# Performance work log

Hardware: AMD Instinct MI355X
Metric: run time of the kernel (lower is better)

Reference implementation:

```python
"""Hybrid diffusion / flow-matching backbone: one inference step of DEPTH interleaved layers.

Layer i uses token mixer (i mod 4): 0 short gated conv, 1 multi-scale pooling,
2 chunked spatial-gating MLP, 3 bidirectional HGRN2. Each is followed by a gated
ConvFFN. Pre-RMSNorm with adaLN shift/scale/gate, plain residuals, final RMSNorm.

Inputs
  x_prompt  (BATCH, SEQ, D_MODEL)          context tokens of new requests (group i)
  x_sample  (DEC_BATCH, DEC_SEQ, D_MODEL)  noisy latent tokens, flattened GRID_W-wide grid (group ii)
  state_rec (DEC_BATCH, N_HGRN, 2, HGRN_HEADS, HGRN_DK, HGRN_DV) cached final context scan
            states (axis 2: 0 forward, 1 backward) of every HGRN2 layer, PAST_LEN context tokens
  c         (DEC_BATCH, D_MODEL)  conditioning vectors of the latent requests
  c_ctx     (D_MODEL,)            learned constant modulation vector of context tokens
  then the shared weights.
Outputs (tuple)
  y_prompt      (BATCH, SEQ, D_MODEL)
  y_sample      (DEC_BATCH, DEC_SEQ, D_MODEL)
  new_state_rec (BATCH, N_HGRN, 2, HGRN_HEADS, HGRN_DK, HGRN_DV)  same layout as state_rec
"""
import math
import jax, jax.numpy as jnp
from jax import lax

D_MODEL = 1024
BATCH = 16
SEQ = 256
DEPTH = 4
DEC_BATCH = 4
DEC_SEQ = 4096

GRID_W = 64
N_MIXERS = 4
RMS_EPS = 1e-6
CONV_W = 3
POOL_WINDOWS = (2, 4, 8, 16)
POOL_GROUP = D_MODEL // len(POOL_WINDOWS)
SGU_CHUNK = 128
SGU_GROUPS = 8
SGU_DIM = D_MODEL // SGU_GROUPS
HGRN_HEADS = 8
HGRN_DK = D_MODEL // HGRN_HEADS
HGRN_DV = D_MODEL // HGRN_HEADS
HGRN_CHUNK = 32
D_FF = 2816
POS_BASE = 10000.0


def _layers_of(kind):
    return len(range(kind, DEPTH, N_MIXERS))


def rmsnorm(x, g):
    xf = x.astype(jnp.float32)
    y = xf * lax.rsqrt(jnp.mean(xf * xf, axis=-1, keepdims=True) + RMS_EPS)
    return (y * g.astype(jnp.float32)).astype(x.dtype)


def adaln_params(cvec, w, b):
    m = jax.nn.silu(cvec) @ w + b
    return jnp.split(m[:, None, :], 6, axis=-1)


def modulate(h, shift, scale):
    return h * (1.0 + scale) + shift


def dwconv3(h, w):
    hp = jnp.pad(h, ((0, 0), (1, 1), (0, 0)))
    return hp[:, :-2] * w[0] + hp[:, 1:-1] * w[1] + hp[:, 2:] * w[2]


def grid_pos_embed(n_tokens):
    rows = n_tokens // GRID_W
    rr, cc = jnp.meshgrid(jnp.arange(rows, dtype=jnp.float32), jnp.arange(GRID_W, dtype=jnp.float32), indexing='ij')
    rr, cc = rr.reshape(-1, 1), cc.reshape(-1, 1)
    quarter = D_MODEL // 4
    freq = jnp.exp(-math.log(POS_BASE) * jnp.arange(quarter, dtype=jnp.float32) / quarter)
    return jnp.concatenate([jnp.sin(rr * freq), jnp.cos(rr * freq), jnp.sin(cc * freq), jnp.cos(cc * freq)], axis=-1)


def short_conv_mixer(h, w_in, w_dw, w_out):
    bg, cg, xh = jnp.split(h @ w_in, 3, axis=-1)
    return (bg * dwconv3(cg * xh, w_dw)) @ w_out


def pool_mixer(h, w_group, scale):
    B, T, D = h.shape
    hf = h.astype(jnp.float32)
    csum = jnp.concatenate([jnp.zeros((B, 1, D), jnp.float32), jnp.cumsum(hf, axis=1)], axis=1)
    t = jnp.arange(T)
    outs = []
    for g, w in enumerate(POOL_WINDOWS):
        lo = jnp.maximum(t - w // 2, 0)
        hi = jnp.minimum(t + w // 2, T)
        sl = slice(g * POOL_GROUP, (g + 1) * POOL_GROUP)
        cg = csum[:, :, sl]
        mean = (cg[:, hi] - cg[:, lo]) / (hi - lo).astype(jnp.float32)[None, :, None]
        pooled = (mean - hf[:, :, sl]).astype(h.dtype)
        outs.append(pooled @ w_group[g])
    return jnp.concatenate(outs, axis=-1) * scale


def sgu_mixer(h, w_in, norm_g, w_s, b_s, w_out):
    B, T, D = h.shape
    u, v = jnp.split(jax.nn.gelu(h @ w_in), 2, axis=-1)
    v = rmsnorm(v, norm_g).reshape(B, T // SGU_CHUNK, SGU_CHUNK, SGU_GROUPS, SGU_DIM)
    s = jnp.einsum('gpq,bnqgc->bnpgc', w_s, v) + b_s.T[None, None, :, :, None]
    return (u * s.reshape(B, T, D)) @ w_out


def hgrn_lower_bounds(lb_param):
    p = jax.nn.softmax(lb_param.astype(jnp.float32), axis=0)
    return jnp.cumsum(p, axis=0) - p[0:1]


def hgrn_scan(q, k, v, logf, s0):
    B, T, H, _ = q.shape

    def to_chunks(a):
        return a.reshape(B, T // HGRN_CHUNK, HGRN_CHUNK, H, a.shape[-1]).transpose(1, 0, 3, 2, 4)

    mask = jnp.tril(jnp.ones((HGRN_CHUNK, HGRN_CHUNK), dtype=bool))

    def step(S, xs):
        qc, kc, vc, lfc = xs
        bc = jnp.cumsum(lfc, axis=2)
        o_inter = jnp.einsum('bhtd,bhde->bhte', qc * jnp.exp(bc), S)
        diff = bc[:, :, :, None, :] - bc[:, :, None, :, :]
        decay = jnp.where(mask[:, :, None], jnp.exp(jnp.minimum(diff, 0.0)), 0.0)
        scores = jnp.einsum('bhtd,bhtsd,bhsd->bhts', qc, decay, kc)
        o_intra = jnp.einsum('bhts,bhse->bhte', scores, vc)
        last = bc[:, :, -1:, :]
        S_new = jnp.exp(last[:, :, 0])[..., None] * S + jnp.einsum('bhsd,bhse->bhde', kc * jnp.exp(last - bc), vc)
        return S_new, o_inter + o_intra

    s_final, o = lax.scan(step, s0, (to_chunks(q), to_chunks(k), to_chunks(v), to_chunks(logf)))
    o = o.transpose(1, 0, 3, 2, 4).reshape(B, T, H, -1)
    return o, s_final


def hgrn_mixer(h, w_in, lb, norm_g, w_out, s0):
    B, T, D = h.shape
    q, zf, zb, inp, g = jnp.split(h @ w_in, 5, axis=-1)

    def heads(a):
        return a.reshape(B, T, HGRN_HEADS, -1).astype(jnp.float32)

    def gates(z, lb_d):
        lbh = lb_d.reshape(HGRN_HEADS, HGRN_DK)
        logf = jnp.logaddexp(jnp.log(lbh), jnp.log1p(-lbh) + jax.nn.log_sigmoid(z))
        k = (1.0 - lbh) * jax.nn.sigmoid(-z)
        return logf, k

    qh, ih = heads(q), heads(inp)
    lf_f, k_f = gates(heads(zf), lb[0])
    lf_b, k_b = gates(heads(zb), lb[1])
    s0 = s0.astype(jnp.float32)
    o_f, s_f = hgrn_scan(qh, k_f, ih, lf_f, s0[:, 0])
    o_b, s_b = hgrn_scan(qh[:, ::-1], k_b[:, ::-1], ih[:, ::-1], lf_b[:, ::-1], s0[:, 1])
    o = o_f + o_b[:, ::-1]
    o = rmsnorm(o, norm_g.reshape(HGRN_HEADS, HGRN_DV)).astype(h.dtype).reshape(B, T, D)
    return (o * jax.nn.silu(g)) @ w_out, jnp.stack([s_f, s_b], axis=1)


def conv_ffn(h, w_up, w_dw, w_down):
    a, b = jnp.split(dwconv3(h @ w_up, w_dw), 2, axis=-1)
    return (jax.nn.silu(a) * b) @ w_down


def setup_inputs(seed: int = 0) -> dict:
    key = jax.random.key(seed)
    ks = iter(jax.random.split(key, 32))

    def nrm(shape, scale):
        return scale * jax.random.normal(next(ks), shape, jnp.float32)

    n_a, n_b, n_c, n_d = (_layers_of(k) for k in range(N_MIXERS))
    D = D_MODEL
    return {
        'x_prompt': nrm((BATCH, SEQ, D), 1.0),
        'x_sample': nrm((DEC_BATCH, DEC_SEQ, D), 1.0),
        'state_rec': nrm((DEC_BATCH, n_d, 2, HGRN_HEADS, HGRN_DK, HGRN_DV), 0.5),
        'c': nrm((DEC_BATCH, D), 1.0),
        'c_ctx': nrm((D,), 1.0),
        'ada_w': nrm((DEPTH, D, 6 * D), 0.5 * D ** -0.5),
        'ada_b': nrm((DEPTH, 6 * D), 0.01),
        'norm_g': 1.0 + nrm((DEPTH, 2, D), 0.1),
        'final_g': 1.0 + nrm((D,), 0.1),
        'conv_w_in': nrm((n_a, D, 3 * D), D ** -0.5),
        'conv_w_dw': nrm((n_a, CONV_W, D), CONV_W ** -0.5),
        'conv_w_out': nrm((n_a, D, D), D ** -0.5),
        'pool_w': nrm((n_b, len(POOL_WINDOWS), POOL_GROUP, POOL_GROUP), POOL_GROUP ** -0.5),
        'pool_scale': 1.0 + nrm((n_b, D), 0.1),
        'sgu_w_in': nrm((n_c, D, 2 * D), D ** -0.5),
        'sgu_norm_g': 1.0 + nrm((n_c, D), 0.1),
        'sgu_w_s': nrm((n_c, SGU_GROUPS, SGU_CHUNK, SGU_CHUNK), SGU_CHUNK ** -0.5),
        'sgu_b_s': 1.0 + nrm((n_c, SGU_GROUPS, SGU_CHUNK), 0.1),
        'sgu_w_out': nrm((n_c, D, D), D ** -0.5),
        'hgrn_w_in': nrm((n_d, D, 5 * D), D ** -0.5),
        'hgrn_lb': nrm((DEPTH, 2, D), 0.1),
        'hgrn_norm_g': 1.0 + nrm((n_d, D), 0.1),
        'hgrn_w_out': nrm((n_d, D, D), D ** -0.5),
        'ffn_w_up': nrm((DEPTH, D, 2 * D_FF), D ** -0.5),
        'ffn_w_dw': nrm((DEPTH, CONV_W, 2 * D_FF), CONV_W ** -0.5),
        'ffn_w_down': nrm((DEPTH, D_FF, D), D_FF ** -0.5),
    }


def reference(x_prompt, x_sample, state_rec, c, c_ctx, ada_w, ada_b, norm_g, final_g,
              conv_w_in, conv_w_dw, conv_w_out, pool_w, pool_scale,
              sgu_w_in, sgu_norm_g, sgu_w_s, sgu_b_s, sgu_w_out,
              hgrn_w_in, hgrn_lb, hgrn_norm_g, hgrn_w_out,
              ffn_w_up, ffn_w_dw, ffn_w_down):
    xp = x_prompt
    xs = x_sample + grid_pos_embed(x_sample.shape[1]).astype(x_sample.dtype)[None]
    lbs = hgrn_lower_bounds(hgrn_lb)
    ctx_states = []
    for i in range(DEPTH):
        kind, j = i % N_MIXERS, i // N_MIXERS
        mp = adaln_params(c_ctx[None], ada_w[i], ada_b[i])
        ms = adaln_params(c, ada_w[i], ada_b[i])
        hp = modulate(rmsnorm(xp, norm_g[i, 0]), mp[0], mp[1])
        hs = modulate(rmsnorm(xs, norm_g[i, 0]), ms[0], ms[1])
        if kind == 0:
            yp = short_conv_mixer(hp, conv_w_in[j], conv_w_dw[j], conv_w_out[j])
            ys = short_conv_mixer(hs, conv_w_in[j], conv_w_dw[j], conv_w_out[j])
        elif kind == 1:
            yp = pool_mixer(hp, pool_w[j], pool_scale[j])
            ys = pool_mixer(hs, pool_w[j], pool_scale[j])
        elif kind == 2:
            yp = sgu_mixer(hp, sgu_w_in[j], sgu_norm_g[j], sgu_w_s[j], sgu_b_s[j], sgu_w_out[j])
            ys = sgu_mixer(hs, sgu_w_in[j], sgu_norm_g[j], sgu_w_s[j], sgu_b_s[j], sgu_w_out[j])
        else:
            zero_state = jnp.zeros((xp.shape[0], 2, HGRN_HEADS, HGRN_DK, HGRN_DV), jnp.float32)
            yp, sp = hgrn_mixer(hp, hgrn_w_in[j], lbs[i], hgrn_norm_g[j], hgrn_w_out[j], zero_state)
            ys, _ = hgrn_mixer(hs, hgrn_w_in[j], lbs[i], hgrn_norm_g[j], hgrn_w_out[j], state_rec[:, j])
            ctx_states.append(sp)
        xp = xp + mp[2] * yp
        xs = xs + ms[2] * ys
        hp = modulate(rmsnorm(xp, norm_g[i, 1]), mp[3], mp[4])
        hs = modulate(rmsnorm(xs, norm_g[i, 1]), ms[3], ms[4])
        xp = xp + mp[5] * conv_ffn(hp, ffn_w_up[i], ffn_w_dw[i], ffn_w_down[i])
        xs = xs + ms[5] * conv_ffn(hs, ffn_w_up[i], ffn_w_dw[i], ffn_w_down[i])
    new_state_rec = jnp.stack(ctx_states, axis=1)
    y_prompt = rmsnorm(xp, final_g)
    y_sample = rmsnorm(xs, final_g)
    return (y_prompt, y_sample, new_state_rec)
```

## Files before the change

### kernel.hip

```cpp
#include <hip/hip_runtime.h>
#include <hip/hip_cooperative_groups.h>
#include <stdint.h>
#include <stdio.h>
namespace cg = cooperative_groups;

#define DEVINL __device__ __forceinline__
typedef unsigned short bfr;
using bf16x8 = __attribute__((ext_vector_type(8))) short;
using f32x4 = __attribute__((ext_vector_type(4))) float;
using u32x4 = __attribute__((ext_vector_type(4))) unsigned int;

constexpr int DM = 1024;
constexpr int MTOK = 20480;
constexpr int NPROMPT = 4096;
constexpr int DFF = 2816;
constexpr int HALF_FF = 1408;
constexpr float EPS = 1e-6f;

constexpr size_t OFF_MODP = 0;
constexpr size_t OFF_MOD = 7864320;
constexpr size_t OFF_LBS = OFF_MOD + 491520;
constexpr size_t OFF_BAR = OFF_LBS + 8192;
constexpr size_t OFF_WB = 8388608;
constexpr size_t OFF_H = 41943040;
constexpr size_t OFF_BIG = 83886080;
constexpr size_t WS_NEED = OFF_BIG + 251658240ull + 33554432ull + 262144ull;
constexpr size_t WB_IN = 0, WB_OUT = 5242880, WB_UP = 6291456, WB_DOWN = 12058624;

struct Params {
  const float* in[26];
  float* out;
  char* ws;
};

DEVINL int otid() { int t = threadIdx.x; asm volatile("" : "+v"(t)); return t; }
DEVINL int osg(int x) { asm volatile("" : "+s"(x)); return x; }
typedef __bf16 hbf16x2 __attribute__((ext_vector_type(2)));
typedef float hf32x2 __attribute__((ext_vector_type(2)));
DEVINL uint32_t pk2(float a, float b) {
  hf32x2 v = {a, b};
  hbf16x2 r = __builtin_convertvector(v, hbf16x2);
  return __builtin_bit_cast(uint32_t, r);
}
DEVINL bfr f2bf(float f) { return (bfr)(pk2(f, 0.f) & 0xffffu); }
DEVINL float bf2f(bfr h) { return __uint_as_float(((uint32_t)h) << 16); }
DEVINL float frcp(float x) { return __builtin_amdgcn_rcpf(x); }
DEVINL float bflo(uint32_t u) { return __uint_as_float(u << 16); }
DEVINL float bfhi(uint32_t u) { return __uint_as_float(u & 0xffff0000u); }
DEVINL int cond_of(int m) { return m < NPROMPT ? 0 : 1 + ((m - NPROMPT) >> 12); }
DEVINL float silu_f(float x) { return x * frcp(1.f + __expf(-x)); }
DEVINL float gelu_tanh_f(float x) {
  float y = 0.7978845608028654f * (x + 0.044715f * x * x * x);
  float t = 1.f - 2.f * frcp(__expf(2.f * y) + 1.f);
  return 0.5f * x * (1.f + t);
}
DEVINL float shx(float v, int o, int lane) {
  return __int_as_float(__builtin_amdgcn_ds_bpermute((lane ^ o) << 2, __float_as_int(v)));
}
DEVINL float wave_sum(float v, int lane) {
#pragma unroll
  for (int o = 32; o > 0; o >>= 1) v += shx(v, o, lane);
  return v;
}

DEVINL void tok_pos(int m, int& tl, int& T) {
  if (m < NPROMPT) { tl = m & 255; T = 256; } else { tl = (m - NPROMPT) & 4095; T = 4096; }
}

struct EpiNoPre {};
#define EPI_ELEMENTWISE_TILE                                                                       \
  typedef EpiNoPre Pre;                                                                             \
  DEVINL Pre pre(int tn, int tid) const { return Pre{}; }                                           \
  DEVINL void tile(const f32x4 (&acc)[4][4], const Pre& pre_, int m0, int n0, int tn, int wm, int wn, int l15, \
                   int quad, int tid, char* smem) const {                                           \
    _Pragma("unroll") for (int mt = 0; mt < 4; ++mt)                                                \
      _Pragma("unroll") for (int nt = 0; nt < 4; ++nt)                                              \
        (*this)(m0 + wm * 64 + mt * 16 + l15, n0 + wn * 64 + nt * 16 + quad * 4, acc[mt][nt]);      \
  }
struct EpiStore {
  bfr* C; int ldc;
  DEVINL void tile256(const f32x4 (&acc)[8][4], const EpiNoPre& pre_, int m0, int n0, int tn, int wm, int wn, int l15,
                      int quad, int tid, char* smem) const {
#pragma unroll
    for (int mt = 0; mt < 8; ++mt)
#pragma unroll
      for (int nt = 0; nt < 4; ++nt)
        (*this)(m0 + wm * 128 + mt * 16 + l15, n0 + wn * 64 + nt * 16 + quad * 4, acc[mt][nt]);
  }
  DEVINL void operator()(int m, int n, f32x4 v) const {
    uint2 o; o.x = pk2(v[0], v[1]); o.y = pk2(v[2], v[3]);
    *(uint2*)(C + (size_t)m * ldc + n) = o;
  }
  EPI_ELEMENTWISE_TILE
};
struct EpiGelu {
  bfr* C; int ldc;
  DEVINL void operator()(int m, int n, f32x4 v) const {
    uint2 o; o.x = pk2(gelu_tanh_f(v[0]), gelu_tanh_f(v[1])); o.y = pk2(gelu_tanh_f(v[2]), gelu_tanh_f(v[3]));
    *(uint2*)(C + (size_t)m * ldc + n) = o;
  }
  EPI_ELEMENTWISE_TILE
};
struct EpiResid {
  float* X; const float* gate; const float* cscale; int coff;
  typedef EpiNoPre Pre;
  static constexpr bool kSplit = false;
  DEVINL Pre pre(int tn, int tid) const { return Pre{}; }
  DEVINL void tile(const f32x4 (&acc)[4][4], const Pre& pre_, int m0, int n0, int tn, int wm, int wn, int l15,
                   int quad, int tid, char* smem) const {
    const int cond = cond_of(m0);
    const int nb = n0 + wn * 64 + quad * 4;
    f32x4 gs[4];
#pragma unroll
    for (int nt = 0; nt < 4; ++nt) {
      gs[nt] = *(const f32x4*)(gate + cond * 6144 + nb + nt * 16);
      if (cscale) gs[nt] = gs[nt] * *(const f32x4*)(cscale + nb + nt * 16);
    }
    float* xb = X + (size_t)(m0 + wm * 64 + l15) * DM + coff + nb;
#pragma unroll
    for (int hm = 0; hm < 2; ++hm) {
      f32x4 xv[2][4];
#pragma unroll
      for (int mi = 0; mi < 2; ++mi)
#pragma unroll
        for (int nt = 0; nt < 4; ++nt)
          xv[mi][nt] = *(const f32x4*)(xb + (size_t)((hm * 2 + mi) * 16) * DM + nt * 16);
#pragma unroll
      for (int mi = 0; mi < 2; ++mi)
#pragma unroll
        for (int nt = 0; nt < 4; ++nt)
          *(f32x4*)(xb + (size_t)((hm * 2 + mi) * 16) * DM + nt * 16) = xv[mi][nt] + gs[nt] * acc[hm * 2 + mi][nt];
    }
  }
};


#define LDS3 __attribute__((address_space(3)))
DEVINL void lds_barrier() { asm volatile("s_waitcnt lgkmcnt(0)\n\ts_barrier" ::: "memory"); }
template <class Epi>
DEVINL void gemm_phase(const bfr* __restrict__ A, int lda, const bfr* __restrict__ Bt, int ldb, int N, int K,
                       const Epi& epi, char* smem, int bid, int nblk) {
  const int tid = otid(), lane = tid & 63, wave = tid >> 6;
  const int wm = wave >> 1, wn = wave & 1, l15 = lane & 15, quad = lane >> 4;
  const int tilesN = N >> 7;
  const int ntiles = (MTOK >> 7) * tilesN;
  const int nk = K >> 6;
  const int srow0 = wave * 8 + (lane >> 3);
  const int lc = (lane & 7) ^ ((srow0 >> 1) & 7);
  const int fsw = (l15 >> 1) & 7;
  char* const dst0 = smem + wave * 1024 + lane * 16;
#define TILE_DECODE(t_, tm_, tn_) {                                                        \
    const int xcd_ = (t_) & 7, u_ = (t_) >> 3, g16_ = 16 * tilesN;                         \
    int ur_;                                                                               \
    if (u_ < g16_) { const int gs_ = 8 * tilesN; const int g_ = u_ / gs_, r_ = u_ - g_ * gs_; tn_ = r_ >> 3; ur_ = g_ * 8 + (r_ & 7); } \
    else { const int r_ = u_ - g16_; tn_ = r_ >> 2; ur_ = 16 + (r_ & 3); }                 \
    tm_ = ur_ * 8 + xcd_; }
#define GLDS_STAGE(pa_, pb_, st_, kt_)                                                                    \
  {                                                                                                       \
    _Pragma("unroll") for (int i = 0; i < 4; ++i) {                                                       \
      __builtin_amdgcn_global_load_lds((const unsigned*)((pa_) + (size_t)(i * 32) * lda + (kt_) * 64),    \
                                       (LDS3 unsigned*)(dst0 + (st_) * 32768 + i * 4096), 16, 0, 0);      \
      __builtin_amdgcn_global_load_lds((const unsigned*)((pb_) + (size_t)(i * 32) * ldb + (kt_) * 64),    \
                                       (LDS3 unsigned*)(dst0 + (st_) * 32768 + 16384 + i * 4096), 16, 0, 0); \
    }                                                                                                     \
  }
  int tile = bid;
  if (tile >= ntiles) return;
  int tm, tn;
  TILE_DECODE(tile, tm, tn)
  const bfr* gA = A + (size_t)((tm << 7) + srow0) * lda + lc * 8;
  const bfr* gB = Bt + (size_t)((tn << 7) + srow0) * ldb + lc * 8;
  __syncthreads();
  GLDS_STAGE(gA, gB, 0, 0)
  for (; tile < ntiles; tile += nblk) {
    const int m0 = tm << 7, n0 = tn << 7, tn_cur = tn;
    const bool has_next = (tile + nblk < ntiles);
    const bfr* gAn = gA; const bfr* gBn = gB;
    if (has_next) {
      TILE_DECODE(tile + nblk, tm, tn)
      gAn = A + (size_t)((tm << 7) + srow0) * lda + lc * 8;
      gBn = Bt + (size_t)((tn << 7) + srow0) * ldb + lc * 8;
    }
    typename Epi::Pre pre = epi.pre(tn_cur, tid);
    f32x4 acc[4][4];
#pragma unroll
    for (int i = 0; i < 4; ++i)
#pragma unroll
      for (int j = 0; j < 4; ++j) acc[i][j] = f32x4{0.f, 0.f, 0.f, 0.f};
    __syncthreads();
    for (int kt = 0; kt < nk; ++kt) {
      const int st = kt & 1;
      const bool cur = (kt + 1 < nk);
      const bool any = cur || has_next;
      const bfr* sa = cur ? gA + (kt + 1) * 64 : gAn;
      const bfr* sb = cur ? gB + (kt + 1) * 64 : gBn;
      char* sd = dst0 + (cur ? (st ^ 1) : 0) * 32768;
      const char* cA = smem + st * 32768 + (wm * 64 + l15) * 128;
      const char* cB = smem + st * 32768 + 16384 + (wn * 64 + l15) * 128;
      {
        const int co0 = (quad ^ fsw) * 16, co1 = ((4 + quad) ^ fsw) * 16;
        bf16x8 af0[4], bf0[4], af1[4], bf1[4];
#pragma unroll
        for (int i = 0; i < 4; ++i) {
          af0[i] = *(const bf16x8*)(cA + i * 2048 + co0);
          bf0[i] = *(const bf16x8*)(cB + i * 2048 + co0);
        }
#pragma unroll
        for (int i = 0; i < 4; ++i) {
          af1[i] = *(const bf16x8*)(cA + i * 2048 + co1);
          bf1[i] = *(const bf16x8*)(cB + i * 2048 + co1);
        }
        __builtin_amdgcn_sched_barrier(0);
#pragma unroll
        for (int mt = 0; mt < 4; ++mt) {
#pragma unroll
          for (int nt = 0; nt < 4; ++nt)
            acc[mt][nt] = __builtin_amdgcn_mfma_f32_16x16x32_bf16(bf0[nt], af0[mt], acc[mt][nt], 0, 0, 0);
          if (any) {
            __builtin_amdgcn_global_load_lds((const unsigned*)(sa + (size_t)(mt * 32) * lda), (LDS3 unsigned*)(sd + mt * 4096), 16, 0, 0);
            __builtin_amdgcn_global_load_lds((const unsigned*)(sb + (size_t)(mt * 32) * ldb), (LDS3 unsigned*)(sd + 16384 + mt * 4096), 16, 0, 0);
          }
          __builtin_amdgcn_sched_barrier(0);
        }
#pragma unroll
        for (int mt = 0; mt < 4; ++mt)
#pragma unroll
          for (int nt = 0; nt < 4; ++nt)
            acc[mt][nt] = __builtin_amdgcn_mfma_f32_16x16x32_bf16(bf1[nt], af1[mt], acc[mt][nt], 0, 0, 0);
        __builtin_amdgcn_sched_barrier(0);
      }
      if (kt + 1 < nk) __syncthreads();
    }
    epi.tile(acc, pre, m0, n0, tn_cur, wm, wn, l15, quad, tid, smem);
    gA = gAn; gB = gBn;
  }
}

constexpr int EDGE_LD = 2 * DFF;
struct FfnPre { f32x4 wa[3], wb[3]; };
DEVINL void ffn_conv_rows(const bfr* T, const FfnPre& pre_, bfr* ACT, float* EDGE, int m0, int n0, int tn, int tid) {
  const int c4 = (tid & 15) * 4, r0 = (tid >> 4) * 8;
  const int ja = tn * 64 + c4;
  int tl, Tlen; tok_pos(m0, tl, Tlen);
  const bool top_ok = (tl == 0), bot_ok = (tl + 128 == Tlen);
  if (tid < 128) {
    const int e = tid >> 5, c = (tid & 31) * 4;
    const int r = (e < 2) ? e : 124 + e;
    const uint2 v = *(const uint2*)(T + r * 136 + c);
    *(f32x4*)(EDGE + ((size_t)(m0 >> 7) * 4 + e) * EDGE_LD + n0 + c) = f32x4{bflo(v.x), bfhi(v.x), bflo(v.y), bfhi(v.y)};
  }
  const f32x4 zero = f32x4{0.f, 0.f, 0.f, 0.f};
#define LDT(dst, row, col) { const uint2 v_ = *(const uint2*)(T + (row) * 136 + (col)); dst = f32x4{bflo(v_.x), bfhi(v_.x), bflo(v_.y), bfhi(v_.y)}; }
  f32x4 pa = zero, pb = zero, ca, cb, na, nb;
  if (r0 > 0) { LDT(pa, r0 - 1, c4) LDT(pb, r0 - 1, 64 + c4) }
  LDT(ca, r0, c4) LDT(cb, r0, 64 + c4)
#pragma unroll
  for (int i = 0; i < 8; ++i) {
    const int r = r0 + i;
    if (r < 127) { LDT(na, r + 1, c4) LDT(nb, r + 1, 64 + c4) }
    else { na = zero; nb = zero; }
    const bool ok = (r > 0 || top_ok) && (r < 127 || bot_ok);
    if (ok) {
      const f32x4 a = pre_.wa[0] * pa + pre_.wa[1] * ca + pre_.wa[2] * na;
      const f32x4 b = pre_.wb[0] * pb + pre_.wb[1] * cb + pre_.wb[2] * nb;
      uint2 o;
      o.x = pk2(silu_f(a[0]) * b[0], silu_f(a[1]) * b[1]);
      o.y = pk2(silu_f(a[2]) * b[2], silu_f(a[3]) * b[3]);
      *(uint2*)(ACT + (size_t)(m0 + r) * DFF + ja) = o;
    }
    pa = ca; pb = cb; ca = na; cb = nb;
  }
#undef LDT
}
struct EpiFfnUp {
  bfr* ACT; float* EDGE; const float* wdw;
  typedef FfnPre Pre;
  DEVINL Pre pre(int tn, int tid) const {
    Pre q;
    const int ja = tn * 64 + (tid & 15) * 4;
#pragma unroll
    for (int t = 0; t < 3; ++t) {
      q.wa[t] = *(const f32x4*)(wdw + t * (2 * DFF) + ja);
      q.wb[t] = *(const f32x4*)(wdw + t * (2 * DFF) + DFF + ja);
    }
    return q;
  }
  DEVINL void tile(const f32x4 (&acc)[4][4], const Pre& pre_, int m0, int n0, int tn, int wm, int wn, int l15, int quad,
                   int tid, char* smem) const {
    bfr* T = (bfr*)(smem + 32768);
    lds_barrier();
#pragma unroll
    for (int mt = 0; mt < 4; ++mt)
#pragma unroll
      for (int nt = 0; nt < 4; ++nt) {
        uint2 o; o.x = pk2(acc[mt][nt][0], acc[mt][nt][1]); o.y = pk2(acc[mt][nt][2], acc[mt][nt][3]);
        *(uint2*)(T + (wm * 64 + mt * 16 + l15) * 136 + wn * 64 + nt * 16 + quad * 4) = o;
      }
    lds_barrier();
    ffn_conv_rows(T, pre_, ACT, EDGE, m0, n0, tn, tid);
  }
  DEVINL void tile256(const f32x4 (&acc)[8][4], const Pre& pre_, int m0, int n0, int tn, int wm, int wn, int l15, int quad,
                      int tid, char* smem) const {
    bfr* T = (bfr*)(smem + 24576);
#pragma unroll
    for (int hh = 0; hh < 2; ++hh) {
      lds_barrier();
      if (wm == hh) {
#pragma unroll
        for (int mt = 0; mt < 8; ++mt)
#pragma unroll
          for (int nt = 0; nt < 4; ++nt) {
            uint2 o; o.x = pk2(acc[mt][nt][0], acc[mt][nt][1]); o.y = pk2(acc[mt][nt][2], acc[mt][nt][3]);
            *(uint2*)(T + (mt * 16 + l15) * 136 + wn * 64 + nt * 16 + quad * 4) = o;
          }
      }
      lds_barrier();
      ffn_conv_rows(T, pre_, ACT, EDGE, m0 + hh * 128, n0, tn, tid);
    }
  }
};


template <class Epi>
DEVINL void gemm256_phase(const bfr* __restrict__ A, int lda, const bfr* __restrict__ Bt, int ldb, int N, int K,
                          const Epi& epi, char* smem, int bid, int nblk) {
  const int tid = otid(), lane = tid & 63, wave = tid >> 6;
  const int wm = wave >> 1, wn = wave & 1, l15 = lane & 15, quad = lane >> 4;
  const int tilesN = N >> 7;
  const int ntiles = (MTOK >> 8) * tilesN;
  const int nk = K >> 5;
  const int srow0 = wave * 16 + (lane >> 2);
  const int lc = (lane & 3) ^ ((0 - (lane >> 4)) & 3);
  const int fsw = (0 - (l15 >> 2)) & 3;
  char* const dst0 = smem + wave * 1024 + lane * 16;
#define TILE_DECODE2(t_, tm_, tn_) { const int xcd_ = (t_) & 7, u_ = (t_) >> 3; const int ur_ = u_ / tilesN; tn_ = u_ - ur_ * tilesN; tm_ = ur_ * 8 + xcd_; }
#define GLDS_STAGE2(pa_, pb_, st_, kt_)                                                                   \
  {                                                                                                       \
    _Pragma("unroll") for (int i = 0; i < 4; ++i)                                                         \
      __builtin_amdgcn_global_load_lds((const unsigned*)((pa_) + (size_t)(i * 64) * lda + (kt_) * 32),    \
                                       (LDS3 unsigned*)(dst0 + (st_) * 24576 + i * 4096), 16, 0, 0);      \
    _Pragma("unroll") for (int i = 0; i < 2; ++i)                                                         \
      __builtin_amdgcn_global_load_lds((const unsigned*)((pb_) + (size_t)(i * 64) * ldb + (kt_) * 32),    \
                                       (LDS3 unsigned*)(dst0 + (st_) * 24576 + 16384 + i * 4096), 16, 0, 0); \
  }
  int tile = bid;
  if (tile >= ntiles) return;
  int tm, tn;
  TILE_DECODE2(tile, tm, tn)
  const bfr* gA = A + (size_t)((tm << 8) + srow0) * lda + lc * 8;
  const bfr* gB = Bt + (size_t)((tn << 7) + srow0) * ldb + lc * 8;
  __syncthreads();
  GLDS_STAGE2(gA, gB, 0, 0)
  for (; tile < ntiles; tile += nblk) {
    const int m0 = tm << 8, n0 = tn << 7, tn_cur = tn;
    const bool has_next = (tile + nblk < ntiles);
    const bfr* gAn = gA; const bfr* gBn = gB;
    if (has_next) {
      TILE_DECODE2(tile + nblk, tm, tn)
      gAn = A + (size_t)((tm << 8) + srow0) * lda + lc * 8;
      gBn = Bt + (size_t)((tn << 7) + srow0) * ldb + lc * 8;
    }
    f32x4 acc[8][4];
#pragma unroll
    for (int i = 0; i < 8; ++i)
#pragma unroll
      for (int j = 0; j < 4; ++j) acc[i][j] = f32x4{0.f, 0.f, 0.f, 0.f};
    __syncthreads();
    for (int kt = 0; kt < nk; ++kt) {
      const int st = kt & 1;
      const bool cur = (kt + 1 < nk);
      const bool any = cur || has_next;
      const bfr* sa = cur ? gA + (kt + 1) * 32 : gAn;
      const bfr* sb = cur ? gB + (kt + 1) * 32 : gBn;
      char* sd = dst0 + (cur ? (st ^ 1) : 0) * 24576;
      const char* cA = smem + st * 24576 + (wm * 128 + l15) * 64 + ((quad ^ fsw) * 16);
      const char* cB = smem + st * 24576 + 16384 + (wn * 64 + l15) * 64 + ((quad ^ fsw) * 16);
      bf16x8 bfg[4];
#pragma unroll
      for (int i = 0; i < 4; ++i) bfg[i] = *(const bf16x8*)(cB + i * 1024);
#pragma unroll
      for (int hm = 0; hm < 2; ++hm) {
        bf16x8 af[4];
#pragma unroll
        for (int i = 0; i < 4; ++i) af[i] = *(const bf16x8*)(cA + (hm * 4 + i) * 1024);
        __builtin_amdgcn_sched_barrier(0);
#pragma unroll
        for (int mt = 0; mt < 4; ++mt) {
#pragma unroll
          for (int nt = 0; nt < 4; ++nt)
            acc[hm * 4 + mt][nt] = __builtin_amdgcn_mfma_f32_16x16x32_bf16(bfg[nt], af[mt], acc[hm * 4 + mt][nt], 0, 0, 0);
          const int g = hm * 4 + mt;
          if (any && g < 4)
            __builtin_amdgcn_global_load_lds((const unsigned*)(sa + (size_t)(g * 64) * lda), (LDS3 unsigned*)(sd + g * 4096), 16, 0, 0);
          else if (any && g < 6)
            __builtin_amdgcn_global_load_lds((const unsigned*)(sb + (size_t)((g - 4) * 64) * ldb), (LDS3 unsigned*)(sd + 16384 + (g - 4) * 4096), 16, 0, 0);
          __builtin_amdgcn_sched_barrier(0);
        }
      }
      if (kt + 1 < nk) __syncthreads();
    }
    {
      typename Epi::Pre pre = epi.pre(tn_cur, tid);
      epi.tile256(acc, pre, m0, n0, tn_cur, wm, wn, l15, quad, tid, smem);
    }
    gA = gAn; gB = gBn;
  }
}

DEVINL void ffn_edge_phase(const float* __restrict__ EDGE, const float* __restrict__ wdw, bfr* __restrict__ ACT, int bid, int nblk) {
  const int gt = bid * 256 + otid(), nt = nblk * 256;
  for (int i = gt; i < 160 * 2 * 704; i += nt) {
    const int cg4 = i % 704, r2 = i / 704, side = r2 & 1, tm = r2 >> 1;
    const int m0 = tm << 7;
    int tl, Tlen; tok_pos(m0, tl, Tlen);
    if (side == 0 ? (tl == 0) : (tl + 128 == Tlen)) continue;
    const int ja = cg4 * 4;
    const int nb_ = ja >> 6, cc = ja & 63;
    const int ea = nb_ * 128 + cc, eb = ea + 64;
    const float* prev; const float* cur; const float* next;
    if (side == 0) {
      prev = EDGE + ((size_t)(tm - 1) * 4 + 3) * EDGE_LD; cur = EDGE + ((size_t)tm * 4 + 0) * EDGE_LD; next = EDGE + ((size_t)tm * 4 + 1) * EDGE_LD;
    } else {
      prev = EDGE + ((size_t)tm * 4 + 2) * EDGE_LD; cur = EDGE + ((size_t)tm * 4 + 3) * EDGE_LD; next = EDGE + ((size_t)(tm + 1) * 4 + 0) * EDGE_LD;
    }
    const f32x4 a = *(const f32x4*)(wdw + ja) * *(const f32x4*)(prev + ea) + *(const f32x4*)(wdw + 2 * DFF + ja) * *(const f32x4*)(cur + ea) +
                    *(const f32x4*)(wdw + 4 * DFF + ja) * *(const f32x4*)(next + ea);
    const f32x4 b = *(const f32x4*)(wdw + DFF + ja) * *(const f32x4*)(prev + eb) + *(const f32x4*)(wdw + 3 * DFF + ja) * *(const f32x4*)(cur + eb) +
                    *(const f32x4*)(wdw + 5 * DFF + ja) * *(const f32x4*)(next + eb);
    uint2 o;
    o.x = pk2(silu_f(a[0]) * b[0], silu_f(a[1]) * b[1]);
    o.y = pk2(silu_f(a[2]) * b[2], silu_f(a[3]) * b[3]);
    const int m = m0 + (side ? 127 : 0);
    *(uint2*)(ACT + (size_t)m * DFF + ja) = o;
  }
}

DEVINL int up_perm(int n0) {
  if (n0 < DFF) return (n0 >> 6) * 128;
  return ((n0 - DFF) >> 6) * 128 + 64;
}
DEVINL void conv_matrix(const float* __restrict__ src, int K, int N, bfr* __restrict__ dst, int perm,
                        char* smem, int bid, int nblk) {
  float* sT = (float*)smem;
  const int tid = otid();
  const int tilesN = N >> 6;
  const int ntiles = (K >> 6) * tilesN;
  const int r = tid >> 4, c4 = tid & 15;
  int t = bid;
  if (t >= ntiles) return;
  f32x4 v0, v1, v2, v3;
  {
    const int tk = t / tilesN, tn = t - tk * tilesN;
    const float* sp = src + (size_t)((tk << 6) + r) * N + (tn << 6) + c4 * 4;
    v0 = *(const f32x4*)(sp); v1 = *(const f32x4*)(sp + (size_t)16 * N);
    v2 = *(const f32x4*)(sp + (size_t)32 * N); v3 = *(const f32x4*)(sp + (size_t)48 * N);
  }
  for (; t < ntiles; t += nblk) {
    const int tk = t / tilesN, tn = t - tk * tilesN;
    const int k0 = tk << 6, n0 = tn << 6;
    __syncthreads();
    {
      float* d = sT + r * 65 + c4 * 4;
      d[0] = v0[0]; d[1] = v0[1]; d[2] = v0[2]; d[3] = v0[3];
      d[16 * 65 + 0] = v1[0]; d[16 * 65 + 1] = v1[1]; d[16 * 65 + 2] = v1[2]; d[16 * 65 + 3] = v1[3];
      d[32 * 65 + 0] = v2[0]; d[32 * 65 + 1] = v2[1]; d[32 * 65 + 2] = v2[2]; d[32 * 65 + 3] = v2[3];
      d[48 * 65 + 0] = v3[0]; d[48 * 65 + 1] = v3[1]; d[48 * 65 + 2] = v3[2]; d[48 * 65 + 3] = v3[3];
    }
    if (t + nblk < ntiles) {
      const int t2 = t + nblk;
      const int tk2 = t2 / tilesN, tn2 = t2 - tk2 * tilesN;
      const float* sp = src + (size_t)((tk2 << 6) + r) * N + (tn2 << 6) + c4 * 4;
      v0 = *(const f32x4*)(sp); v1 = *(const f32x4*)(sp + (size_t)16 * N);
      v2 = *(const f32x4*)(sp + (size_t)32 * N); v3 = *(const f32x4*)(sp + (size_t)48 * N);
    }
    __syncthreads();
    const int n = tid >> 2, kc = tid & 3;
    uint32_t w[8];
#pragma unroll
    for (int j = 0; j < 8; ++j)
      w[j] = pk2(sT[(kc * 16 + 2 * j) * 65 + n], sT[(kc * 16 + 2 * j + 1) * 65 + n]);
    const int nd = (perm ? up_perm(n0) : n0) + n;
    bfr* dp = dst + (size_t)nd * K + k0 + kc * 16;
    *(uint4*)dp = make_uint4(w[0], w[1], w[2], w[3]);
    *(uint4*)(dp + 8) = make_uint4(w[4], w[5], w[6], w[7]);
  }
}

DEVINL void phase0a(const Params& p, char* smem, int bid, int nblk) {
  const int tid = otid();
  float* sc = (float*)smem;
  float* modp = (float*)(p.ws + OFF_MODP);
  const float* cvec = p.in[3];
  const float* cctx = p.in[4];
  const float* ada_w = p.in[5];
  for (int job = bid; job < 384; job += nblk) {
    const int l = job / 96, r = job - l * 96, ks = r / 6, cgp = r - ks * 6;
    __syncthreads();
    for (int i = tid; i < 320; i += 256) {
      const int cond = i >> 6, kk = i & 63;
      const float v = cond == 0 ? cctx[ks * 64 + kk] : cvec[(cond - 1) * DM + ks * 64 + kk];
      sc[i] = silu_f(v);
    }
    __syncthreads();
    const int col = cgp * 1024 + tid * 4;
    const float* wp = ada_w + ((size_t)l * DM + ks * 64) * 6144 + col;
    float a[5][4];
#pragma unroll
    for (int c = 0; c < 5; ++c)
#pragma unroll
      for (int j = 0; j < 4; ++j) a[c][j] = 0.f;
#pragma unroll 8
    for (int kk = 0; kk < 64; ++kk) {
      const float4 w = *(const float4*)(wp + (size_t)kk * 6144);
#pragma unroll
      for (int c = 0; c < 5; ++c) {
        const float s = sc[c * 64 + kk];
        a[c][0] += s * w.x; a[c][1] += s * w.y; a[c][2] += s * w.z; a[c][3] += s * w.w;
      }
    }
#pragma unroll
    for (int c = 0; c < 5; ++c)
      *(float4*)(modp + ((size_t)(ks * 4 + l) * 5 + c) * 6144 + col) = make_float4(a[c][0], a[c][1], a[c][2], a[c][3]);
  }
  const int gt = bid * 256 + tid, nt = nblk * 256;
  {
    const float* lb = p.in[20];
    float* lbs = (float*)(p.ws + OFF_LBS);
    for (int i = gt; i < 2048; i += nt) {
      const float v0 = lb[i], v1 = lb[2048 + i], v2 = lb[4096 + i], v3 = lb[6144 + i];
      const float mx = fmaxf(fmaxf(v0, v1), fmaxf(v2, v3));
      const float e0 = expf(v0 - mx), e1 = expf(v1 - mx), e2 = expf(v2 - mx), e3 = expf(v3 - mx);
      lbs[i] = (e1 + e2 + e3) / (e0 + e1 + e2 + e3);
    }
  }
  float* X = p.out;
  {
    const float4* xp = (const float4*)p.in[0];
    float4* xo = (float4*)X;
    for (int i = gt; i < NPROMPT * DM / 4; i += nt) xo[i] = xp[i];
    const float* xs = p.in[1];
    for (int i = gt; i < 4096 * 256; i += nt) {
      const int t = i >> 8, c = (i & 255) * 4;
      const int part = c >> 8;
      const float pos = (float)((part < 2) ? (t >> 6) : (t & 63));
      float pe[4];
#pragma unroll
      for (int j = 0; j < 4; ++j) {
        const int jj = (c + j) & 255;
        const float freq = expf((-9.210340371976184f * (float)jj) / 256.0f);
        const float arg = pos * freq;
        pe[j] = (part & 1) ? cosf(arg) : sinf(arg);
      }
#pragma unroll
      for (int b = 0; b < 4; ++b) {
        const size_t off = ((size_t)b * 4096 + t) * DM + c;
        float4 v = *(const float4*)(xs + off);
        v.x += pe[0]; v.y += pe[1]; v.z += pe[2]; v.w += pe[3];
        *(float4*)(X + (size_t)NPROMPT * DM + off) = v;
      }
// ... 480 lines not shown
    }
  }
}

DEVINL void ffn_act_phase(const bfr* __restrict__ UP, const float* __restrict__ wdw, int hf, bfr* __restrict__ ACT, int bid, int nblk) {
  const int gt = bid * 256 + otid(), nt = nblk * 256;
  for (int i = gt; i < MTOK * 176; i += nt) {
    const int m = i / 176, j = (i - m * 176) * 8;
    int tl, T; tok_pos(m, tl, T);
    const bfr* ur = UP + (size_t)m * DFF;
    float a[8], b[8];
#pragma unroll
    for (int q = 0; q < 8; ++q) { a[q] = 0.f; b[q] = 0.f; }
#pragma unroll
    for (int tap = 0; tap < 3; ++tap) {
      const int d = tap - 1;
      if ((d < 0 && tl == 0) || (d > 0 && tl == T - 1)) continue;
      const bfr* nr = ur + (ptrdiff_t)d * DFF;
      const uint4 av = *(const uint4*)(nr + j);
      const uint4 bv = *(const uint4*)(nr + HALF_FF + j);
      const float* wa = wdw + tap * (2 * DFF) + hf * HALF_FF + j;
      const float* wb = wdw + tap * (2 * DFF) + DFF + hf * HALF_FF + j;
      const float4 wa0 = *(const float4*)wa, wa1 = *(const float4*)(wa + 4);
      const float4 wb0 = *(const float4*)wb, wb1 = *(const float4*)(wb + 4);
      a[0] += wa0.x * bflo(av.x); a[1] += wa0.y * bfhi(av.x); a[2] += wa0.z * bflo(av.y); a[3] += wa0.w * bfhi(av.y);
      a[4] += wa1.x * bflo(av.z); a[5] += wa1.y * bfhi(av.z); a[6] += wa1.z * bflo(av.w); a[7] += wa1.w * bfhi(av.w);
      b[0] += wb0.x * bflo(bv.x); b[1] += wb0.y * bfhi(bv.x); b[2] += wb0.z * bflo(bv.y); b[3] += wb0.w * bfhi(bv.y);
      b[4] += wb1.x * bflo(bv.z); b[5] += wb1.y * bfhi(bv.z); b[6] += wb1.z * bflo(bv.w); b[7] += wb1.w * bfhi(bv.w);
    }
    uint4 o;
    o.x = pk2(silu_f(a[0]) * b[0], silu_f(a[1]) * b[1]);
    o.y = pk2(silu_f(a[2]) * b[2], silu_f(a[3]) * b[3]);
    o.z = pk2(silu_f(a[4]) * b[4], silu_f(a[5]) * b[5]);
    o.w = pk2(silu_f(a[6]) * b[6], silu_f(a[7]) * b[7]);
    *(uint4*)(ACT + (size_t)m * DFF + hf * HALF_FF + j) = o;
  }
}


#define XB_TMO      128
#define XB_XCNT(j)  (256  + 64 * (j))
#define XB_XSUB(j)  (1280 + 64 * (j))
#define XB_XGEN(j)  (2304 + 64 * (j))
#define XB_TOP      3328
#define XB_TOPGEN   3392
#define XCD_BAR_WORDS 3456
#define XB_SPIN_CAP (1u << 22)
#define LAS __attribute__((address_space(3)))
DEVINL unsigned xb_ld(unsigned* p) { return __hip_atomic_load(p, __ATOMIC_RELAXED, __HIP_MEMORY_SCOPE_AGENT); }
DEVINL unsigned xb_add(unsigned* p, unsigned v) { return __hip_atomic_fetch_add(p, v, __ATOMIC_RELAXED, __HIP_MEMORY_SCOPE_AGENT); }
DEVINL unsigned xb_xcc_id() { return (unsigned)__builtin_amdgcn_s_getreg((3 << 11) | 20) & 0xFu; }
#define XB_SPIN(cond, bar) do { unsigned _sp = 0; while (cond) { __builtin_amdgcn_s_sleep(1); \
    if ((++_sp & 255u) == 0u) { if (xb_ld(&(bar)[XB_TMO])) break; if (_sp > XB_SPIN_CAP) { atomicAdd(&(bar)[XB_TMO], 1u); break; } } } } while (0)
struct XcdBarrier { unsigned* bar; unsigned x; volatile LAS unsigned* st; };
DEVINL XcdBarrier xcd_barrier_post(unsigned* bar, volatile LAS unsigned* st) {
  XcdBarrier b; b.bar = bar; b.x = xb_xcc_id(); b.st = st;
  if (threadIdx.x == 0) (void)xb_add(&bar[XB_XCNT(b.x)], 1u);
  return b;
}
DEVINL void xcd_barrier_complete(unsigned* bar, unsigned x, unsigned& nloc, unsigned& nx) {
  const unsigned G = gridDim.x * gridDim.y * gridDim.z;
  unsigned sum, cnt, mine, sp = 0u;
  for (;;) {
    sum = 0u; cnt = 0u; mine = 0u;
#pragma unroll
    for (unsigned j = 0; j < 16; ++j) { const unsigned c = xb_ld(&bar[XB_XCNT(j)]); sum += c; cnt += (c > 0u) ? 1u : 0u; mine = (j == x) ? c : mine; }
    if (sum == G) break;
    __builtin_amdgcn_s_sleep(1);
    if ((++sp & 255u) == 0u) { if (xb_ld(&bar[XB_TMO])) break; if (sp > XB_SPIN_CAP) { atomicAdd(&bar[XB_TMO], 1u); break; } }
  }
  nloc = mine > 0u ? mine : 1u; nx = cnt > 0u ? cnt : 1u;
}
DEVINL void xcd_barrier(const XcdBarrier& b) {
  asm volatile("s_waitcnt vmcnt(0)" ::: "memory");
  __syncthreads();
  if (threadIdx.x == 0) {
    unsigned* bar = b.bar;
    unsigned bx = b.x;
    asm volatile("" : "+s"(bar), "+s"(bx));
    __builtin_amdgcn_s_waitcnt(0);
    unsigned nloc = b.st[0], nx = b.st[1];
    if (nloc == 0u) { xcd_barrier_complete(bar, bx, nloc, nx); b.st[0] = nloc; b.st[1] = nx; }
    const unsigned old = xb_add(&bar[XB_XSUB(bx)], 1u);
    const unsigned gen = old / nloc;
    if (old + 1u == (gen + 1u) * nloc) {
      __builtin_amdgcn_fence(__ATOMIC_RELEASE, "agent");
      asm volatile("s_waitcnt vmcnt(0)" ::: "memory");
      const unsigned og = xb_add(&bar[XB_TOP], 1u);
      const unsigned tg = og / nx;
      if (og + 1u == (tg + 1u) * nx) xb_add(&bar[XB_TOPGEN], 1u);
      else XB_SPIN(xb_ld(&bar[XB_TOPGEN]) == tg, bar);
      __builtin_amdgcn_fence(__ATOMIC_ACQUIRE, "agent");
      xb_add(&bar[XB_XGEN(bx)], 1u);
      asm volatile("s_waitcnt vmcnt(0)" ::: "memory");
    } else {
      XB_SPIN(xb_ld(&bar[XB_XGEN(bx)]) == gen, bar);
      __builtin_amdgcn_fence(__ATOMIC_ACQUIRE, "agent");
      asm volatile("s_waitcnt vmcnt(0)" ::: "memory");
    }
  }
  __syncthreads();
}

constexpr int SMEM_BYTES = 77824;

__global__ void __launch_bounds__(256, 2) mega_kernel(Params p) {
  __shared__ __attribute__((aligned(16))) char smem[SMEM_BYTES];
  cg::grid_group grid = cg::this_grid();
  __shared__ uint4 xb_words;
  if (threadIdx.x == 0) xb_words = make_uint4(0u, 0u, 0u, 0u);
  __syncthreads();
  XcdBarrier xb = xcd_barrier_post((unsigned*)(p.ws + OFF_BAR), (volatile LAS unsigned*)&xb_words);
  const int bid = blockIdx.x, nblk = gridDim.x;

  phase0a(p, smem, osg(bid), nblk);
  grid.sync();
  phase0b(p, osg(bid), nblk);
  xcd_barrier(xb);

  for (int layer = 0; layer < 4; ++layer) {
    Params q = p;
    {
      size_t oz = 0;
      asm volatile("" : "+s"(oz));
      q.ws = p.ws + oz;
      q.out = p.out + oz;
    }
    float* X = q.out;
    bfr* WB = (bfr*)(q.ws + OFF_WB);
    bfr* H = (bfr*)(q.ws + OFF_H);
    bfr* BIG = (bfr*)(q.ws + OFF_BIG);
    const float* MOD = (const float*)(q.ws + OFF_MOD);
    const float* modl = MOD + layer * 30720;
    if (layer == 0) {
      conv_matrix(q.in[9], 1024, 3072, WB + WB_IN, 0, smem, osg(bid), nblk);
      conv_matrix(q.in[11], 1024, 1024, WB + WB_OUT, 0, smem, osg(bid), nblk);
    } else if (layer == 1) {
      for (int g = 0; g < 4; ++g) conv_matrix(q.in[12] + g * 65536, 256, 256, WB + WB_IN + g * 65536, 0, smem, osg(bid), nblk);
    } else if (layer == 2) {
      conv_matrix(q.in[14], 1024, 2048, WB + WB_IN, 0, smem, osg(bid), nblk);
      conv_matrix(q.in[18], 1024, 1024, WB + WB_OUT, 0, smem, osg(bid), nblk);
    } else {
      conv_matrix(q.in[19], 1024, 5120, WB + WB_IN, 0, smem, osg(bid), nblk);
      conv_matrix(q.in[22], 1024, 1024, WB + WB_OUT, 0, smem, osg(bid), nblk);
    }
    conv_matrix(q.in[23] + (size_t)layer * 1024 * 5632, 1024, 5632, WB + WB_UP, 1, smem, osg(bid), nblk);
    conv_matrix(q.in[25] + (size_t)layer * DFF * 1024, DFF, 1024, WB + WB_DOWN, 0, smem, osg(bid), nblk);
    norm_phase(X, q.in[7] + (layer * 2 + 0) * DM, modl, 0, 1024, H, osg(bid), nblk);
    xcd_barrier(xb);

    if (layer == 0) {
      bfr* G = BIG;
      bfr* U = BIG + (size_t)MTOK * 3072;
      gemm_phase(H, DM, WB + WB_IN, 1024, 3072, 1024, EpiStore{G, 3072}, smem, osg(bid), nblk);
      xcd_barrier(xb);
      shortconv_ew_phase(G, q.in[10], U, osg(bid), nblk);
      xcd_barrier(xb);
      gemm_phase(U, DM, WB + WB_OUT, 1024, 1024, 1024, EpiResid{X, modl + 2048, nullptr, 0}, smem, osg(bid), nblk);
      xcd_barrier(xb);
    } else if (layer == 1) {
      bfr* P = BIG;
      pool_ew_phase(H, P, osg(bid), nblk);
      xcd_barrier(xb);
      for (int g = 0; g < 4; ++g)
        gemm_phase(P + g * 256, DM, WB + WB_IN + g * 65536, 256, 256, 256,
                   EpiResid{X, modl + 2048 + g * 256, q.in[13] + g * 256, g * 256}, smem, osg(bid), nblk);
      xcd_barrier(xb);
    } else if (layer == 2) {
      bfr* UV = BIG;
      gemm_phase(H, DM, WB + WB_IN, 1024, 2048, 1024, EpiGelu{UV, 2048}, smem, osg(bid), nblk);
      xcd_barrier(xb);
      sgu_norm_phase(UV, q.in[15], osg(bid), nblk);
      xcd_barrier(xb);
      sgu_spatial_phase(UV, q.in[16], q.in[17], smem, osg(bid), nblk);
      xcd_barrier(xb);
      gemm_phase(UV, 2048, WB + WB_OUT, 1024, 1024, 1024, EpiResid{X, modl + 2048, nullptr, 0}, smem, osg(bid), nblk);
      xcd_barrier(xb);
    } else {
      bfr* QZ = BIG;
      gemm_phase(H, DM, WB + WB_IN, 1024, 5120, 1024, EpiStore{QZ, 5120}, smem, osg(bid), nblk);
      xcd_barrier(xb);
      hgrn_scan_phase(q, smem, osg(bid), nblk, 0);
      xcd_barrier(xb);
      hgrn_combine_phase(q, osg(bid), nblk);
      xcd_barrier(xb);
      hgrn_scan_phase(q, smem, osg(bid), nblk, 1);
      xcd_barrier(xb);
      hgrn_gate_phase(q, q.in[21], osg(bid), nblk);
      xcd_barrier(xb);
      gemm_phase(H, DM, WB + WB_OUT, 1024, 1024, 1024, EpiResid{X, modl + 2048, nullptr, 0}, smem, osg(bid), nblk);
      xcd_barrier(xb);
    }

    norm_phase(X, q.in[7] + (layer * 2 + 1) * DM, modl, 3072, 4096, H, osg(bid), nblk);
    xcd_barrier(xb);
    bfr* ACT = BIG;
    float* EDGE = (float*)(q.ws + OFF_BIG + 115343360ull);
    const float* wdw = q.in[24] + (size_t)layer * 3 * 2 * DFF;
    gemm_phase(H, DM, WB + WB_UP, 1024, 2 * DFF, 1024, EpiFfnUp{ACT, EDGE, wdw}, smem, osg(bid), nblk);
    xcd_barrier(xb);
    ffn_edge_phase(EDGE, wdw, ACT, osg(bid), nblk);
    xcd_barrier(xb);
    gemm_phase(ACT, DFF, WB + WB_DOWN, DFF, 1024, DFF, EpiResid{X, modl + 5120, nullptr, 0}, smem, osg(bid), nblk);
    xcd_barrier(xb);
  }
  final_norm_phase(p.out, p.in[8], osg(bid), nblk);
}

extern "C" void kernel_launch(void* const* d_in, const int* in_sizes, int n_in, void* d_out, int out_size,
                              void* d_ws, size_t ws_size, hipStream_t stream) {
  static int grid_blocks = 0;
  if (!grid_blocks) {
    int dev = 0, cus = 0, per_cu = 0;
    hipGetDevice(&dev);
    hipDeviceGetAttribute(&cus, hipDeviceAttributeMultiprocessorCount, dev);
    hipOccupancyMaxActiveBlocksPerMultiprocessor(&per_cu, mega_kernel, 256, 0);
    if (per_cu > 2) per_cu = 2;
    if (per_cu < 1) per_cu = 1;
    grid_blocks = cus * per_cu;
  }
  if (ws_size < WS_NEED) { fprintf(stderr, "workspace too small: %zu < %zu\n", ws_size, (size_t)WS_NEED); return; }
  Params p{};
  for (int i = 0; i < 26; ++i) p.in[i] = (const float*)d_in[i];
  p.out = (float*)d_out;
  p.ws = (char*)d_ws;
  hipMemsetAsync((char*)d_ws + OFF_BAR, 0, XCD_BAR_WORDS * 4, stream);
  void* args[] = {&p};
  hipError_t e = hipLaunchCooperativeKernel((void*)mega_kernel, dim3(grid_blocks), dim3(256), args, 0, stream);
  if (e != hipSuccess) fprintf(stderr, "cooperative launch failed: %s (grid %d)\n", hipGetErrorString(e), grid_blocks);
}
```

Baseline: 3.661 ms.

## Add single-buffered 256x128 GEMM with cross-tile DMA prefetch for wide projections

```diff
diff --git a/kernel.hip b/kernel.hip
--- a/kernel.hip
+++ b/kernel.hip
@@ -70,6 +70,7 @@
 struct EpiNoPre {};
 #define EPI_ELEMENTWISE_TILE                                                                       \
   typedef EpiNoPre Pre;                                                                             \
+  static constexpr bool kLdsEpi = false;                                                            \
   DEVINL Pre pre(int tn, int tid) const { return Pre{}; }                                           \
   DEVINL void tile(const f32x4 (&acc)[4][4], const Pre& pre_, int m0, int n0, int tn, int wm, int wn, int l15, \
                    int quad, int tid, char* smem) const {                                           \
@@ -104,6 +105,7 @@
 struct EpiResid {
   float* X; const float* gate; const float* cscale; int coff;
   typedef EpiNoPre Pre;
+  static constexpr bool kLdsEpi = false;
   static constexpr bool kSplit = false;
   DEVINL Pre pre(int tn, int tid) const { return Pre{}; }
   DEVINL void tile(const f32x4 (&acc)[4][4], const Pre& pre_, int m0, int n0, int tn, int wm, int wn, int l15,
@@ -275,6 +277,7 @@
 struct EpiFfnUp {
   bfr* ACT; float* EDGE; const float* wdw;
   typedef FfnPre Pre;
+  static constexpr bool kLdsEpi = true;
   DEVINL Pre pre(int tn, int tid) const {
     Pre q;
     const int ja = tn * 64 + (tid & 15) * 4;
@@ -301,7 +304,7 @@
   }
   DEVINL void tile256(const f32x4 (&acc)[8][4], const Pre& pre_, int m0, int n0, int tn, int wm, int wn, int l15, int quad,
                       int tid, char* smem) const {
-    bfr* T = (bfr*)(smem + 24576);
+    bfr* T = (bfr*)smem;
 #pragma unroll
     for (int hh = 0; hh < 2; ++hh) {
       lds_barrier();
@@ -405,6 +408,101 @@
     }
     gA = gAn; gB = gBn;
   }
+}
+
+
+template <class Epi>
+DEVINL void gemm256s_phase(const bfr* __restrict__ A, int lda, const bfr* __restrict__ Bt, int ldb, int N, int K,
+                           const Epi& epi, char* smem, int bid, int nblk) {
+  const int tid = otid(), lane = tid & 63, wave = tid >> 6;
+  const int wm = wave >> 1, wn = wave & 1, l15 = lane & 15, quad = lane >> 4;
+  const int tilesN = N >> 7;
+  const int ntiles = (MTOK >> 8) * tilesN;
+  const int nk = K >> 6;
+  const int srow0 = wave * 8 + (lane >> 3);
+  const int lc = (lane & 7) ^ ((srow0 >> 1) & 7);
+  const int fsw = (l15 >> 1) & 7;
+  char* const dst0 = smem + wave * 1024 + lane * 16;
+#define TILE_DECODE3(t_, tm_, tn_) { const int xcd_ = (t_) & 7, u_ = (t_) >> 3; const int gs_ = 5 * tilesN; const int g_ = u_ / gs_, r_ = u_ - g_ * gs_; \
+    tn_ = r_ / 5; tm_ = (g_ * 5 + (r_ - tn_ * 5)) * 8 + xcd_; }
+  if (bid >= ntiles) return;
+  int ptile = bid, pkt = 0;
+  bool pvalid = true;
+  int ptm, ptn;
+  TILE_DECODE3(ptile, ptm, ptn)
+  const bfr* pA = A + (size_t)((ptm << 8) + srow0) * lda + lc * 8;
+  const bfr* pB = Bt + (size_t)((ptn << 7) + srow0) * ldb + lc * 8;
+#define DMA_ISSUE3()                                                                                      \
+  {                                                                                                       \
+    _Pragma("unroll") for (int i = 0; i < 8; ++i)                                                         \
+      __builtin_amdgcn_global_load_lds((const unsigned*)(pA + (size_t)(i * 32) * lda + pkt * 64),         \
+                                       (LDS3 unsigned*)(dst0 + i * 4096), 16, 0, 0);                      \
+    _Pragma("unroll") for (int i = 0; i < 4; ++i)                                                         \
+      __builtin_amdgcn_global_load_lds((const unsigned*)(pB + (size_t)(i * 32) * ldb + pkt * 64),         \
+                                       (LDS3 unsigned*)(dst0 + 32768 + i * 4096), 16, 0, 0);              \
+    if (++pkt == nk) {                                                                                    \
+      pkt = 0; ptile += nblk;                                                                             \
+      if (ptile < ntiles) {                                                                               \
+        TILE_DECODE3(ptile, ptm, ptn)                                                                     \
+        pA = A + (size_t)((ptm << 8) + srow0) * lda + lc * 8;                                             \
+        pB = Bt + (size_t)((ptn << 7) + srow0) * ldb + lc * 8;                                            \
+      } else pvalid = false;                                                                              \
+    }                                                                                                     \
+  }
+  __syncthreads();
+  DMA_ISSUE3()
+  bool deferred = false;
+  const char* cA = smem + (wm * 128 + l15) * 128;
+  const char* cB = smem + 32768 + (wn * 64 + l15) * 128;
+  for (int tile = bid; tile < ntiles; tile += nblk) {
+    int tm, tn;
+    TILE_DECODE3(tile, tm, tn)
+    const int m0 = tm << 8, n0 = tn << 7;
+    if (deferred) { DMA_ISSUE3() deferred = false; }
+    f32x4 acc[8][4];
+#pragma unroll
+    for (int i = 0; i < 8; ++i)
+#pragma unroll
+      for (int j = 0; j < 4; ++j) acc[i][j] = f32x4{0.f, 0.f, 0.f, 0.f};
+    for (int kt = 0; kt < nk; ++kt) {
+      asm volatile("s_waitcnt vmcnt(0)\n\ts_barrier" ::: "memory");
+      const int co0 = (quad ^ fsw) * 16, co1 = ((4 + quad) ^ fsw) * 16;
+      bf16x8 af[8], bfg[4];
+#pragma unroll
+      for (int i = 0; i < 4; ++i) bfg[i] = *(const bf16x8*)(cB + i * 2048 + co0);
+#pragma unroll
+      for (int i = 0; i < 8; ++i) af[i] = *(const bf16x8*)(cA + i * 2048 + co0);
+      __builtin_amdgcn_sched_barrier(0);
+#pragma unroll
+      for (int mt = 0; mt < 8; ++mt)
+#pragma unroll
+        for (int nt = 0; nt < 4; ++nt)
+          acc[mt][nt] = __builtin_amdgcn_mfma_f32_16x16x32_bf16(bfg[nt], af[mt], acc[mt][nt], 0, 0, 0);
+      __builtin_amdgcn_sched_barrier(0);
+#pragma unroll
+      for (int i = 0; i < 4; ++i) bfg[i] = *(const bf16x8*)(cB + i * 2048 + co1);
+#pragma unroll
+      for (int i = 0; i < 8; ++i) af[i] = *(const bf16x8*)(cA + i * 2048 + co1);
+      asm volatile("s_waitcnt lgkmcnt(0)\n\ts_barrier" ::: "memory");
+      if (pvalid) {
+        if (Epi::kLdsEpi && kt == nk - 1) deferred = true;
+        else DMA_ISSUE3()
+      }
+      __builtin_amdgcn_sched_barrier(0);
+#pragma unroll
+      for (int mt = 0; mt < 8; ++mt)
+#pragma unroll
+        for (int nt = 0; nt < 4; ++nt)
+          acc[mt][nt] = __builtin_amdgcn_mfma_f32_16x16x32_bf16(bfg[nt], af[mt], acc[mt][nt], 0, 0, 0);
+      __builtin_amdgcn_sched_barrier(0);
+    }
+    {
+      typename Epi::Pre pre = epi.pre(tn, tid);
+      epi.tile256(acc, pre, m0, n0, tn, wm, wn, l15, quad, tid, smem);
+    }
+    if (Epi::kLdsEpi) lds_barrier();
+  }
+  asm volatile("s_waitcnt vmcnt(0)" ::: "memory");
 }
 
 DEVINL void ffn_edge_phase(const float* __restrict__ EDGE, const float* __restrict__ wdw, bfr* __restrict__ ACT, int bid, int nblk) {
@@ -1191,7 +1289,7 @@
     if (layer == 0) {
       bfr* G = BIG;
       bfr* U = BIG + (size_t)MTOK * 3072;
-      gemm_phase(H, DM, WB + WB_IN, 1024, 3072, 1024, EpiStore{G, 3072}, smem, osg(bid), nblk);
+      gemm256s_phase(H, DM, WB + WB_IN, 1024, 3072, 1024, EpiStore{G, 3072}, smem, osg(bid), nblk);
       xcd_barrier(xb);
       shortconv_ew_phase(G, q.in[10], U, osg(bid), nblk);
       xcd_barrier(xb);
@@ -1217,7 +1315,7 @@
       xcd_barrier(xb);
     } else {
       bfr* QZ = BIG;
-      gemm_phase(H, DM, WB + WB_IN, 1024, 5120, 1024, EpiStore{QZ, 5120}, smem, osg(bid), nblk);
+      gemm256s_phase(H, DM, WB + WB_IN, 1024, 5120, 1024, EpiStore{QZ, 5120}, smem, osg(bid), nblk);
       xcd_barrier(xb);
       hgrn_scan_phase(q, smem, osg(bid), nblk, 0);
       xcd_barrier(xb);
@@ -1236,7 +1334,7 @@
     bfr* ACT = BIG;
     float* EDGE = (float*)(q.ws + OFF_BIG + 115343360ull);
     const float* wdw = q.in[24] + (size_t)layer * 3 * 2 * DFF;
-    gemm_phase(H, DM, WB + WB_UP, 1024, 2 * DFF, 1024, EpiFfnUp{ACT, EDGE, wdw}, smem, osg(bid), nblk);
+    gemm256s_phase(H, DM, WB + WB_UP, 1024, 2 * DFF, 1024, EpiFfnUp{ACT, EDGE, wdw}, smem, osg(bid), nblk);
     xcd_barrier(xb);
     ffn_edge_phase(EDGE, wdw, ACT, osg(bid), nblk);
     xcd_barrier(xb);
```

Result: no change. 3.606 ms (-1.5%).
